# Performance work log

Measured on AMD Instinct MI355X. Metric: run time of the kernel, lower is better.

## Reference

```python
"""Hybrid decoder block with parallel head groups: an S5 diagonal state-space group and a gated DeltaNet group.

Inputs:
  x : (BATCH, SEQ, D_MODEL) float32 residual stream
  p : (DEPTH, BATCH, SEQ, PLE_DIM) float32 per-layer input embeddings
  plus all learned parameters (stacked over DEPTH).
Output:
  (BATCH, SEQ, D_MODEL) float32, after the final RMSNorm.

Per layer: h += W_out [S5(u_s) * silu(z_s) ; GDN(q,k,v) * silu(z_d)] with all branch inputs taken
from one combined input projection of RMSNorm(h); then h += sigmoid(h W_g) * RMSNorm(p[i] W_p).
"""
import math
import jax, jax.numpy as jnp
from jax import lax

D_MODEL = 1024
BATCH = 16
SEQ = 2048
DEPTH = 1

D_MIX = D_MODEL
D_SSM = D_MIX // 2
D_DN = D_MIX - D_SSM
SSM_GROUP = 16
SSM_GROUPS = D_SSM // SSM_GROUP
SSM_STATE = 64
DN_HEAD_DIM = 128
DN_HEADS = D_DN // DN_HEAD_DIM
DN_CONV = 4
DN_CHUNK = 64
PLE_DIM = 256
NORM_EPS = 1e-6

SPLIT_1 = D_SSM
SPLIT_2 = SPLIT_1 + D_SSM
SPLIT_3 = SPLIT_2 + D_DN
SPLIT_4 = SPLIT_3 + D_DN
SPLIT_5 = SPLIT_4 + D_DN
SPLIT_6 = SPLIT_5 + D_DN
SPLIT_7 = SPLIT_6 + DN_HEADS
D_IN_PROJ = SPLIT_7 + DN_HEADS


def rms_norm(x, g):
    xf = x.astype(jnp.float32)
    y = xf * lax.rsqrt(jnp.mean(xf * xf, axis=-1, keepdims=True) + NORM_EPS)
    return (y * g.astype(jnp.float32)).astype(x.dtype)


def l2_normalize(x):
    return x * lax.rsqrt(jnp.sum(x * x, axis=-1, keepdims=True) + NORM_EPS)


def _complex_linear_combine(earlier, later):
    a1r, a1i, b1r, b1i = earlier
    a2r, a2i, b2r, b2i = later
    ar = a2r * a1r - a2i * a1i
    ai = a2r * a1i + a2i * a1r
    br = a2r * b1r - a2i * b1i + b2r
    bi = a2r * b1i + a2i * b1r + b2i
    return (ar, ai, br, bi)


def s5_branch(u, A_re, A_im, B_re, B_im, C_re, C_im, D, log_dt, w_glu, b_glu):
    """S5 MIMO diagonal SSM per group of 16 channels, ZOH discretisation, then GELU + GLU.
    u: (B, L, D_SSM) -> (B, L, D_SSM) float32"""
    f32 = jnp.float32
    bsz, L, _ = u.shape
    uf = u.astype(f32)
    ug = uf.reshape(bsz, L, SSM_GROUPS, SSM_GROUP)
    dt = jnp.exp(log_dt.astype(f32))[:, None]
    lr = A_re.astype(f32)
    li = A_im.astype(f32)
    mag = jnp.exp(lr * dt)
    ang = li * dt
    ab_r = mag * jnp.cos(ang)
    ab_i = mag * jnp.sin(ang)
    den = lr * lr + li * li
    nr = ab_r - 1.0
    ni = ab_i
    cr = (nr * lr + ni * li) / den
    ci = (ni * lr - nr * li) / den
    Br = B_re.astype(f32)
    Bi = B_im.astype(f32)
    bb_r = cr[..., None] * Br - ci[..., None] * Bi
    bb_i = cr[..., None] * Bi + ci[..., None] * Br
    bu_r = jnp.einsum('gph,blgh->blgp', bb_r, ug)
    bu_i = jnp.einsum('gph,blgh->blgp', bb_i, ug)
    a_r = jnp.broadcast_to(ab_r, (1, L) + ab_r.shape)
    a_i = jnp.broadcast_to(ab_i, (1, L) + ab_i.shape)
    _, _, s_r, s_i = lax.associative_scan(_complex_linear_combine, (a_r, a_i, bu_r, bu_i), axis=1)
    y = (jnp.einsum('ghp,blgp->blgh', C_re.astype(f32), s_r)
         - jnp.einsum('ghp,blgp->blgh', C_im.astype(f32), s_i))
    y = y.reshape(bsz, L, D_SSM) + D.astype(f32) * uf
    y = jax.nn.gelu(y)
    y = y * jax.nn.sigmoid(y @ w_glu.astype(f32) + b_glu.astype(f32))
    return y


def causal_depthwise_conv(x, w):
    K, C = w.shape
    return lax.conv_general_dilated(x, w[:, None, :], window_strides=(1,), padding=((K - 1, 0),),
                                    dimension_numbers=('NWC', 'WIO', 'NWC'), feature_group_count=C)


def chunk_gated_delta_rule(q, k, v, g, beta):
    """q,k: (B,L,H,Dk) (q pre-scaled), v: (B,L,H,Dv), g: log decay (B,L,H), beta: (B,L,H).
    Recurrence S_t = exp(g_t) S_{t-1} (I - beta_t k_t k_t^T) + beta_t k_t v_t^T, o_t = S_t^T q_t."""
    f32 = jnp.float32
    bsz, L, H, Dk = q.shape
    Dv = v.shape[-1]
    C = DN_CHUNK
    N = L // C

    def to_chunks(t):
        return t.reshape(bsz, N, C, H, -1).transpose(0, 1, 3, 2, 4)

    q, k, v = to_chunks(q), to_chunks(k), to_chunks(v)
    g = g.reshape(bsz, N, C, H).transpose(0, 1, 3, 2)
    beta = beta.reshape(bsz, N, C, H).transpose(0, 1, 3, 2)
    g = jnp.cumsum(g, axis=-1)
    causal = jnp.tril(jnp.ones((C, C), dtype=bool))
    strict = jnp.tril(jnp.ones((C, C), dtype=bool), k=-1)
    diff = g[..., :, None] - g[..., None, :]
    decay = jnp.where(causal, jnp.exp(jnp.where(causal, diff, 0.0)), 0.0)
    k_beta = k * beta[..., None]
    v_beta = v * beta[..., None]
    lower = jnp.where(strict, jnp.einsum('bnhid,bnhjd->bnhij', k_beta, k) * decay, 0.0)
    tri = lower + jnp.eye(C, dtype=f32)
    rhs = jnp.concatenate([v_beta, k_beta * jnp.exp(g)[..., None]], axis=-1)
    sol = lax.linalg.triangular_solve(tri, rhs, left_side=True, lower=True, unit_diagonal=True)
    u = sol[..., :Dv]
    w = sol[..., Dv:]
    attn_intra = jnp.where(causal, jnp.einsum('bnhid,bnhjd->bnhij', q, k) * decay, 0.0)

    def step(S, inp):
        q_c, k_c, u_c, w_c, g_c, a_c = inp
        v_new = u_c - jnp.einsum('bhck,bhkv->bhcv', w_c, S)
        o = (jnp.einsum('bhck,bhkv->bhcv', q_c * jnp.exp(g_c)[..., None], S)
             + jnp.einsum('bhij,bhjv->bhiv', a_c, v_new))
        g_last = g_c[..., -1]
        k_dec = k_c * jnp.exp(g_last[..., None] - g_c)[..., None]
        S = S * jnp.exp(g_last)[..., None, None] + jnp.einsum('bhck,bhcv->bhkv', k_dec, v_new)
        return S, o

    xs = tuple(jnp.moveaxis(t, 1, 0) for t in (q, k, u, w, g, attn_intra))
    S0 = jnp.zeros((bsz, H, Dk, Dv), dtype=f32)
    _, o = lax.scan(step, S0, xs)
    o = jnp.moveaxis(o, 0, 1).transpose(0, 1, 3, 2, 4).reshape(bsz, L, H, Dv)
    return o


def gated_deltanet_branch(q, k, v, z, b_raw, a_raw, conv_w, A_log, dt_bias, norm_g):
    """Gated DeltaNet head group. q,k,v,z: (B,L,D_DN); b_raw,a_raw: (B,L,DN_HEADS) -> (B,L,D_DN)"""
    f32 = jnp.float32
    bsz, L, _ = q.shape
    qkv = jnp.concatenate([q, k, v], axis=-1).astype(f32)
    qkv = jax.nn.silu(causal_depthwise_conv(qkv, conv_w.astype(f32)))
    q, k, v = jnp.split(qkv, [D_DN, 2 * D_DN], axis=-1)
    q = l2_normalize(q.reshape(bsz, L, DN_HEADS, DN_HEAD_DIM)) * (DN_HEAD_DIM ** -0.5)
    k = l2_normalize(k.reshape(bsz, L, DN_HEADS, DN_HEAD_DIM))
    v = v.reshape(bsz, L, DN_HEADS, DN_HEAD_DIM)
    beta = jax.nn.sigmoid(b_raw.astype(f32))
    g = -jnp.exp(A_log.astype(f32)) * jax.nn.softplus(a_raw.astype(f32) + dt_bias.astype(f32))
    o = chunk_gated_delta_rule(q, k, v, g, beta)
    zf = z.astype(f32).reshape(bsz, L, DN_HEADS, DN_HEAD_DIM)
    o = rms_norm(o, norm_g) * jax.nn.silu(zf)
    return o.reshape(bsz, L, D_DN)


def setup_inputs(seed: int = 0) -> dict:
    key = jax.random.key(seed)
    ks = jax.random.split(key, 24)
    f32 = jnp.float32
    nrm = lambda k, s, sc: jax.random.normal(k, s, f32) * sc
    x = jax.random.normal(ks[0], (BATCH, SEQ, D_MODEL), f32)
    p = jax.random.normal(ks[1], (DEPTH, BATCH, SEQ, PLE_DIM), f32)
    norm_mix_g = 1.0 + nrm(ks[2], (DEPTH, D_MODEL), 0.02)
    w_in = nrm(ks[3], (DEPTH, D_MODEL, D_IN_PROJ), D_MODEL ** -0.5)
    n_idx = jnp.arange(SSM_STATE, dtype=f32)
    ssm_A_re = -0.5 + nrm(ks[4], (DEPTH, SSM_GROUPS, SSM_STATE), 0.01)
    ssm_A_im = math.pi * n_idx + nrm(ks[5], (DEPTH, SSM_GROUPS, SSM_STATE), 0.01)
    ssm_B_re = nrm(ks[6], (DEPTH, SSM_GROUPS, SSM_STATE, SSM_GROUP), (2 * SSM_GROUP) ** -0.5)
    ssm_B_im = nrm(ks[7], (DEPTH, SSM_GROUPS, SSM_STATE, SSM_GROUP), (2 * SSM_GROUP) ** -0.5)
    ssm_C_re = nrm(ks[8], (DEPTH, SSM_GROUPS, SSM_GROUP, SSM_STATE), SSM_STATE ** -0.5)
    ssm_C_im = nrm(ks[9], (DEPTH, SSM_GROUPS, SSM_GROUP, SSM_STATE), SSM_STATE ** -0.5)
    ssm_D = nrm(ks[10], (DEPTH, D_SSM), 1.0)
    ssm_log_dt = jax.random.uniform(ks[11], (DEPTH, SSM_GROUPS), f32, math.log(1e-3), math.log(1e-1))
    ssm_w_glu = nrm(ks[12], (DEPTH, D_SSM, D_SSM), D_SSM ** -0.5)
    ssm_b_glu = nrm(ks[13], (DEPTH, D_SSM), 0.01)
    dn_conv_w = nrm(ks[14], (DEPTH, DN_CONV, 3 * D_DN), DN_CONV ** -0.5)
    dn_A_log = jnp.log(jax.random.uniform(ks[15], (DEPTH, DN_HEADS), f32, 1.0, 16.0))
    dt0 = jnp.exp(jax.random.uniform(ks[16], (DEPTH, DN_HEADS), f32, math.log(1e-3), math.log(1e-1)))
    dn_dt_bias = dt0 + jnp.log(-jnp.expm1(-dt0))
    dn_norm_g = 1.0 + nrm(ks[17], (DEPTH, DN_HEAD_DIM), 0.02)
    w_out = nrm(ks[18], (DEPTH, D_MIX, D_MODEL), D_MIX ** -0.5)
    w_ple_proj = nrm(ks[19], (DEPTH, PLE_DIM, D_MODEL), PLE_DIM ** -0.5)
    ple_norm_g = 1.0 + nrm(ks[20], (DEPTH, D_MODEL), 0.02)
    w_ple_gate = nrm(ks[21], (DEPTH, D_MODEL, D_MODEL), D_MODEL ** -0.5)
    final_norm_g = 1.0 + nrm(ks[22], (D_MODEL,), 0.02)
    return {"x": x, "p": p, "norm_mix_g": norm_mix_g, "w_in": w_in,
            "ssm_A_re": ssm_A_re, "ssm_A_im": ssm_A_im, "ssm_B_re": ssm_B_re, "ssm_B_im": ssm_B_im,
            "ssm_C_re": ssm_C_re, "ssm_C_im": ssm_C_im, "ssm_D": ssm_D, "ssm_log_dt": ssm_log_dt,
            "ssm_w_glu": ssm_w_glu, "ssm_b_glu": ssm_b_glu,
            "dn_conv_w": dn_conv_w, "dn_A_log": dn_A_log, "dn_dt_bias": dn_dt_bias, "dn_norm_g": dn_norm_g,
            "w_out": w_out, "w_ple_proj": w_ple_proj, "ple_norm_g": ple_norm_g, "w_ple_gate": w_ple_gate,
            "final_norm_g": final_norm_g}


def reference(x, p, norm_mix_g, w_in, ssm_A_re, ssm_A_im, ssm_B_re, ssm_B_im, ssm_C_re, ssm_C_im,
              ssm_D, ssm_log_dt, ssm_w_glu, ssm_b_glu, dn_conv_w, dn_A_log, dn_dt_bias, dn_norm_g,
              w_out, w_ple_proj, ple_norm_g, w_ple_gate, final_norm_g):
    h = x
    for i in range(DEPTH):
        a = rms_norm(h, norm_mix_g[i])
        proj = a @ w_in[i]
        u_s, z_s, q, k, v, z_d, b_raw, a_raw = jnp.split(
            proj, [SPLIT_1, SPLIT_2, SPLIT_3, SPLIT_4, SPLIT_5, SPLIT_6, SPLIT_7], axis=-1)
        y_s = s5_branch(u_s, ssm_A_re[i], ssm_A_im[i], ssm_B_re[i], ssm_B_im[i], ssm_C_re[i],
                        ssm_C_im[i], ssm_D[i], ssm_log_dt[i], ssm_w_glu[i], ssm_b_glu[i])
        y_s = y_s * jax.nn.silu(z_s.astype(jnp.float32))
        y_d = gated_deltanet_branch(q, k, v, z_d, b_raw, a_raw, dn_conv_w[i], dn_A_log[i],
                                    dn_dt_bias[i], dn_norm_g[i])
        mix = jnp.concatenate([y_s, y_d], axis=-1).astype(h.dtype) @ w_out[i]
        h = h + mix
        e = rms_norm(p[i] @ w_ple_proj[i], ple_norm_g[i])
        h = h + jax.nn.sigmoid(h @ w_ple_gate[i]) * e
    return rms_norm(h, final_norm_g)
```

## Files before the change

kernel.hip:

```cpp
#include <hip/hip_runtime.h>
#include <hip/hip_cooperative_groups.h>
#include <cstdio>
namespace cg = cooperative_groups;

#ifndef REP0
#define REP0 1
#endif
#ifndef REP1
#define REP1 1
#endif
#ifndef REP2
#define REP2 1
#endif
#ifndef REP3
#define REP3 1
#endif
#ifndef REP4
#define REP4 1
#endif
#ifndef MULTI_LAUNCH
#define MULTI_LAUNCH 0
#endif

typedef _Float16 h16;
// ... 93 lines not shown
    tile[k * 65 + tx] = (n < N) ? W[(size_t)(k0 + k) * N + n] : 0.f;
  }
  __syncthreads();
  for (int r = 0; r < 16; ++r) {
    int n = ty * 16 + r;
    WT[(size_t)(n0 + n) * K + k0 + tx] = (h16)tile[tx * 65 + n];
  }
  __syncthreads();
}

__device__ void ssm_table_item(const Params& p, int g, int d, float* lds) {
  float2* sAp = (float2*)lds;
  float2* sW = sAp + 64;
  const int tid = threadIdx.x;
  h16* KTAB = (h16*)(p.ws + OFF_KTAB);
  h16* ETAB = (h16*)(p.ws + OFF_ETAB);
  h16* FTAB = (h16*)(p.ws + OFF_FTAB);
  float* ALPOW = (float*)(p.ws + OFF_ALPOW);
  float* sBr = lds + 256; float* sBi = sBr + 1024; float* sCr = sBi + 1024; float* sCi = sCr + 16 * 65;
  {
    const float4 vbr = ((const float4*)(p.in[I_BRE] + g * 1024))[tid], vbi = ((const float4*)(p.in[I_BIM] + g * 1024))[tid];
    const float4 vcr = ((const float4*)(p.in[I_CRE] + g * 1024))[tid], vci = ((const float4*)(p.in[I_CIM] + g * 1024))[tid];
    *(float4*)(sBr + tid * 4) = vbr; *(float4*)(sBi + tid * 4) = vbi;
    const int ch = (tid * 4) >> 6, cp = (tid * 4) & 63;
    sCr[ch * 65 + cp] = vcr.x; sCr[ch * 65 + cp + 1] = vcr.y; sCr[ch * 65 + cp + 2] = vcr.z; sCr[ch * 65 + cp + 3] = vcr.w;
    sCi[ch * 65 + cp] = vci.x; sCi[ch * 65 + cp + 1] = vci.y; sCi[ch * 65 + cp + 2] = vci.z; sCi[ch * 65 + cp + 3] = vci.w;
  }
  if (tid < 64) {
    const int pp = tid;
    float lr = p.in[I_ARE][g * 64 + pp], li = p.in[I_AIM][g * 64 + pp], dt = expf(p.in[I_LOGDT][g]);
    float mag = expf(lr * dt), ang = li * dt;
    float abr = mag * cosf(ang), abi = mag * sinf(ang);
    float nr = abr - 1.f, ni = abi, den = lr * lr + li * li;
    float cr = (nr * lr + ni * li) / den, ci = (ni * lr - nr * li) / den;
    float apr = 1.f, api = 0.f;
    for (int k = 0; k < d; ++k) { float t0 = apr * abr - api * abi; api = apr * abi + api * abr; apr = t0; }
    sAp[pp] = make_float2(apr, api);
    sW[pp] = make_float2(apr * cr - api * ci, apr * ci + api * cr);
    if (d == 32) { ALPOW[(g * 64 + pp) * 2] = apr; ALPOW[(g * 64 + pp) * 2 + 1] = api; }
  }
  __syncthreads();
  if (d < 32) {
    {
      const int h = tid >> 4, hp = tid & 15;
      float acc = 0.f;
#pragma unroll 8
      for (int pp = 0; pp < 64; ++pp) {
        float2 W = sW[pp];
        float br = sBr[pp * 16 + hp], bi = sBi[pp * 16 + hp];
        float wbr = W.x * br - W.y * bi, wbi = W.x * bi + W.y * br;
        float cr = sCr[h * 65 + pp], ci = sCi[h * 65 + pp];
        acc += cr * wbr - ci * wbi;
      }
      if (d == 0 && h == hp) acc += p.in[I_D][g * 16 + h];
      KTAB[(size_t)(g * 33 + d + 1) * 256 + h * 16 + hp] = (h16)acc;
      if (d == 0) KTAB[(size_t)(g * 33) * 256 + tid] = (h16)0.f;
    }
    {
      const int i = 31 - d;
#pragma unroll
      for (int r = 0; r < 4; ++r) {
        int idx = tid + 256 * r, pp = idx >> 4, hp = idx & 15;
        float2 W = sW[pp];
        float br = sBr[pp * 16 + hp], bi = sBi[pp * 16 + hp];
        float wbr = W.x * br - W.y * bi, wbi = W.x * bi + W.y * br;
        ETAB[((size_t)g * 128 + pp) * 512 + i * 16 + hp] = (h16)wbr;
        ETAB[((size_t)g * 128 + 64 + pp) * 512 + i * 16 + hp] = (h16)wbi;
      }
    }
  }
  if (d >= 1) {
    const int j = d - 1;
#pragma unroll
    for (int r = 0; r < 4; ++r) {
      int idx = tid + 256 * r, h = idx >> 6, pp = idx & 63;
      float2 Ap = sAp[pp];
      float cr = sCr[h * 65 + pp], ci = sCi[h * 65 + pp];
      float re = cr * Ap.x - ci * Ap.y, im = cr * Ap.y + ci * Ap.x;
      FTAB[((size_t)g * 512 + j * 16 + h) * 128 + pp] = (h16)re;
      FTAB[((size_t)g * 512 + j * 16 + h) * 128 + 64 + pp] = (h16)(-im);
    }
  }
  __syncthreads();
}

__device__ void phase0(const Params& p, unsigned char* smem) {
  const int bid = blockIdx.x, nb = gridDim.x, tid = threadIdx.x, wid = tid >> 6, lane = tid & 63;
  float* tile = (float*)smem;
  for (int t = bid; t < 1440; t += nb) {
    if (t < 800) transpose_w(p.in[I_WIN], 1024, 3080, 3200, (h16*)(p.ws + OFF_WIN), t, tile);
    else if (t < 864) transpose_w(p.in[I_WGLU], 512, 512, 512, (h16*)(p.ws + OFF_WGLU), t - 800, tile);
    else if (t < 1120) transpose_w(p.in[I_WOUT], 1024, 1024, 1024, (h16*)(p.ws + OFF_WOUT), t - 864, tile);
    else if (t < 1184) transpose_w(p.in[I_WPP], 256, 1024, 1024, (h16*)(p.ws + OFF_WPP), t - 1120, tile);
    else transpose_w(p.in[I_WGATE], 1024, 1024, 1024, (h16*)(p.ws + OFF_WGATE), t - 1184, tile);
  }
  for (int it = bid; it < 32 * 33; it += nb) ssm_table_item(p, it / 33, it % 33, (float*)smem);
  {
    h16* A0 = (h16*)((unsigned char*)p.out + OUT_OFF_A0);
    const float* x = p.in[I_X];
    const float4* g4 = (const float4*)p.in[I_NMG];
    for (int row = bid * 4 + wid; row < T_TOK; row += nb * 4) {
      const float4* xr = (const float4*)(x + (size_t)row * 1024);
      float4 v[4];
      float ss = 0.f;
#pragma unroll
      for (int i = 0; i < 4; ++i) {
        v[i] = xr[lane + i * 64];
        ss += v[i].x * v[i].x + v[i].y * v[i].y + v[i].z * v[i].z + v[i].w * v[i].w;
      }
      ss = wave_sum(ss);
      float rstd = rsqrtf(ss * (1.f / 1024.f) + 1e-6f);
#pragma unroll
      for (int i = 0; i < 4; ++i) {
        float4 g = g4[lane + i * 64];
        h16x4 o;
        o[0] = (h16)(v[i].x * rstd * g.x); o[1] = (h16)(v[i].y * rstd * g.y);
        o[2] = (h16)(v[i].z * rstd * g.z); o[3] = (h16)(v[i].w * rstd * g.w);
        *(h16x4*)(A0 + (size_t)row * 1024 + (lane + i * 64) * 4) = o;
      }
    }
  }
  {
    h16* PB = (h16*)(p.ws + OFF_PB);
    const float4* p4 = (const float4*)p.in[I_P];
    const size_t n4 = (size_t)T_TOK * 256 / 4;
    for (size_t i = (size_t)bid * 256 + tid; i < n4; i += (size_t)nb * 256) {
      float4 v = p4[i];
      h16x4 o;
      o[0] = (h16)v.x; o[1] = (h16)v.y; o[2] = (h16)v.z; o[3] = (h16)v.w;
      *(h16x4*)(PB + i * 4) = o;
    }
  }
}

enum { EPI_PROJ = 0, EPI_GLU, EPI_PLE, EPI_OUT, EPI_GATE, EPI_LOCAL };

template <int EPI>
__device__ __forceinline__ void gemm_tile(const Params& p, const h16* __restrict__ A, int lda, const h16* __restrict__ Bt, int ldb,
                                          int K, int brow, int bcol, unsigned char* smem) {
  const int tid = threadIdx.x, wid = tid >> 6, lane = tid & 63, wr = wid >> 1, wc = wid & 1, fr = lane & 15, fq = lane >> 4;
  f32x4 acc[4][4];
#pragma unroll
  for (int m = 0; m < 4; ++m)
#pragma unroll
    for (int n = 0; n < 4; ++n) acc[m][n] = f32x4{0.f, 0.f, 0.f, 0.f};
  const int nk = K / 64;
  const h16* ga[4]; const h16* gb[4];
#pragma unroll
  for (int i = 0; i < 4; ++i) {
    const int L = tid + 256 * i, row = L >> 3, cs = (L & 7) ^ (row & 7);
    ga[i] = A + (size_t)(brow + row) * lda + cs * 8;
    gb[i] = Bt + (size_t)(bcol + row) * ldb + cs * 8;
  }
#define GEMM_STAGE(t_, buf_) do { \
    unsigned char* sa_ = smem + (buf_) * 32768 + tid * 16; \
    _Pragma("unroll") for (int i_ = 0; i_ < 4; ++i_) { \
      __builtin_amdgcn_global_load_lds((const unsigned*)(ga[i_] + (t_) * 64), (unsigned*)(sa_ + i_ * 4096), 16, 0, 0); \
      __builtin_amdgcn_global_load_lds((const unsigned*)(gb[i_] + (t_) * 64), (unsigned*)(sa_ + 16384 + i_ * 4096), 16, 0, 0); \
    } \
  } while (0)
  GEMM_STAGE(0, 0);
  for (int t = 0; t < nk; ++t) {
    asm volatile("s_waitcnt vmcnt(0)" ::: "memory");
    __syncthreads();
    if (t + 1 < nk) GEMM_STAGE(t + 1, (t + 1) & 1);
    const unsigned char* SA = smem + (t & 1) * 32768;
    const unsigned char* SB = SA + 16384;
    h16x8 af[2][4], bf[2][4];
#pragma unroll
    for (int kk = 0; kk < 2; ++kk) {
      const int pos = ((kk * 4 + fq) ^ (fr & 7)) << 4;
#pragma unroll
      for (int m = 0; m < 4; ++m) {
        af[kk][m] = *(const h16x8*)(SA + (wr * 64 + m * 16 + fr) * 128 + pos);
        bf[kk][m] = *(const h16x8*)(SB + (wc * 64 + m * 16 + fr) * 128 + pos);
      }
    }
    __builtin_amdgcn_s_setprio(1);
#pragma unroll
    for (int kk = 0; kk < 2; ++kk)
#pragma unroll
      for (int m = 0; m < 4; ++m)
#pragma unroll
        for (int n = 0; n < 4; ++n) acc[m][n] = MFMA(af[kk][m], bf[kk][n], acc[m][n]);
    __builtin_amdgcn_s_setprio(0);
  }
#undef GEMM_STAGE
  __syncthreads();
  float* CT = (float*)smem;
  const int c4 = tid & 31, col = bcol + c4 * 4, r0 = tid >> 5;
  float4 pre_f[16];
  h16x4 pre_a[16], pre_b[16];
  float4 cst = {0.f, 0.f, 0.f, 0.f};
  if constexpr (EPI == EPI_OUT) {
#pragma unroll
    for (int it = 0; it < 16; ++it) pre_f[it] = *(const float4*)(p.in[I_X] + ((size_t)brow + it * 8 + r0) * 1024 + col);
  } else if constexpr (EPI == EPI_GLU) {
    cst = *(const float4*)(p.in[I_BGLU] + col);
#pragma unroll
    for (int it = 0; it < 16; ++it) {
      const size_t row = (size_t)brow + it * 8 + r0;
      pre_a[it] = *(const h16x4*)((const h16*)((unsigned char*)p.out + OUT_OFF_YPRE) + row * 512 + col);
      pre_b[it] = *(const h16x4*)((const h16*)(p.ws + OFF_PROJ) + row * LDP + 512 + col);
    }
  } else if constexpr (EPI == EPI_GATE) {
    cst = *(const float4*)(p.in[I_PLEG] + col);
#pragma unroll
    for (int it = 0; it < 16; ++it) {
      const size_t row = (size_t)brow + it * 8 + r0;
      pre_a[it] = *(const h16x4*)((const h16*)(p.ws + OFF_EH) + row * 1024 + col);
      pre_b[it] = *(const h16x4*)((const h16*)(p.ws + OFF_PROJ) + row * 1024 + col);
    }
    if (tid < 128) {
      const float4 e0 = *(const float4*)((const float*)(p.ws + OFF_EPART) + ((size_t)brow + tid) * 8);
      const float4 e1 = *(const float4*)((const float*)(p.ws + OFF_EPART) + ((size_t)brow + tid) * 8 + 4);
      ((float*)(smem + 67584))[tid] = rsqrtf((e0.x + e0.y + e0.z + e0.w + e1.x + e1.y + e1.z + e1.w) * (1.f / 1024.f) + 1e-6f);
    }
  }
#pragma unroll
  for (int m = 0; m < 4; ++m)
#pragma unroll
    for (int n = 0; n < 4; ++n)
#pragma unroll
      for (int j = 0; j < 4; ++j) CT[(wr * 64 + m * 16 + fq * 4 + j) * 132 + wc * 64 + n * 16 + fr] = acc[m][n][j];
  __syncthreads();
#pragma unroll
  for (int it = 0; it < 16; ++it) {
    const int rl = it * 8 + r0;
    const size_t row = (size_t)brow + rl;
    const float4 v = *(const float4*)(CT + rl * 132 + c4 * 4);
    if constexpr (EPI == EPI_PROJ) {
      if (bcol < 512) {
        h16x4 o; o[0] = (h16)v.x; o[1] = (h16)v.y; o[2] = (h16)v.z; o[3] = (h16)v.w;
        *(h16x4*)((h16*)(p.ws + OFF_US) + ((size_t)(col >> 4) * T_TOK + row) * 16 + (col & 15)) = o;
      } else if (bcol < 3072) {
        h16x4 o; o[0] = (h16)v.x; o[1] = (h16)v.y; o[2] = (h16)v.z; o[3] = (h16)v.w;
        *(h16x4*)((h16*)(p.ws + OFF_PROJ) + row * LDP + col) = o;
      } else if (c4 < 2) {
        *(float4*)((float*)(p.ws + OFF_AB) + row * 8 + c4 * 4) = v;
      }
    } else if constexpr (EPI == EPI_LOCAL) {
      *(float4*)((float*)(p.ws + OFF_LOCALG) + row * 128 + col) = v;
    } else if constexpr (EPI == EPI_GLU) {
      const h16x4 y = pre_a[it], z = pre_b[it];
      h16x4 o;
      o[0] = (h16)((float)y[0] * sigmoidf_(v.x + cst.x) * siluf_((float)z[0]));
      o[1] = (h16)((float)y[1] * sigmoidf_(v.y + cst.y) * siluf_((float)z[1]));
      o[2] = (h16)((float)y[2] * sigmoidf_(v.z + cst.z) * siluf_((float)z[2]));
      o[3] = (h16)((float)y[3] * sigmoidf_(v.w + cst.w) * siluf_((float)z[3]));
      *(h16x4*)((h16*)(p.ws + OFF_MIXIN) + row * 1024 + col) = o;
    } else if constexpr (EPI == EPI_PLE) {
      h16x4 o; o[0] = (h16)v.x; o[1] = (h16)v.y; o[2] = (h16)v.z; o[3] = (h16)v.w;
      *(h16x4*)((h16*)(p.ws + OFF_EH) + row * 1024 + col) = o;
      float s = v.x * v.x + v.y * v.y + v.z * v.z + v.w * v.w;
      s = sum16(s); s += __shfl_xor(s, 16);
      if (c4 == 0) ((float*)(p.ws + OFF_EPART))[row * 8 + (bcol >> 7)] = s;
    } else if constexpr (EPI == EPI_OUT) {
      const float4 xv = pre_f[it];
      h16x4 o; o[0] = (h16)(xv.x + v.x); o[1] = (h16)(xv.y + v.y); o[2] = (h16)(xv.z + v.z); o[3] = (h16)(xv.w + v.w);
      *(h16x4*)((h16*)(p.ws + OFF_PROJ) + row * 1024 + col) = o;
    } else if constexpr (EPI == EPI_GATE) {
      const float rs = ((const float*)(smem + 67584))[rl];
      const h16x4 eh = pre_a[it], hb = pre_b[it];
      float4 hv;
      hv.x = (float)hb[0] + sigmoidf_(v.x) * ((float)eh[0] * rs * cst.x);
      hv.y = (float)hb[1] + sigmoidf_(v.y) * ((float)eh[1] * rs * cst.y);
      hv.z = (float)hb[2] + sigmoidf_(v.z) * ((float)eh[2] * rs * cst.z);
      hv.w = (float)hb[3] + sigmoidf_(v.w) * ((float)eh[3] * rs * cst.w);
      {
        h16x4 o; o[0] = (h16)hv.x; o[1] = (h16)hv.y; o[2] = (h16)hv.z; o[3] = (h16)hv.w;
        *(h16x4*)((h16*)(p.ws + OFF_MIXIN) + row * 1024 + col) = o;
      }
      float s = hv.x * hv.x + hv.y * hv.y + hv.z * hv.z + hv.w * hv.w;
      s = sum16(s); s += __shfl_xor(s, 16);
      if (c4 == 0) ((float*)(p.ws + OFF_OPART))[row * 8 + (bcol >> 7)] = s;
    }
  }
  __syncthreads();
}

__device__ void ssm_item(const Params& p, int b, int g, unsigned char* smem) {
  float* LOCAL = (float*)smem;
  h16* SPREV = (h16*)(smem + 33792);
  h16* KT = (h16*)(smem + 51200);
  unsigned char* ERING = smem + 33792;
  unsigned char* FRING = smem;
  int tid_ = threadIdx.x;
  asm volatile("" : "+v"(tid_));
  const int tid = tid_, w = tid >> 6, lane = tid & 63, fr = lane & 15, fq = lane >> 4;
  const h16* PROJ = (const h16*)(p.ws + OFF_PROJ);
  const h16* Eg = (const h16*)(p.ws + OFF_ETAB) + (size_t)g * 128 * 512;
  const h16* Kg = (const h16*)(p.ws + OFF_KTAB) + (size_t)g * 33 * 256;
  const h16* Fg = (const h16*)(p.ws + OFF_FTAB) + (size_t)g * 512 * 128;
  const float* ALPOW = (const float*)(p.ws + OFF_ALPOW);
  h16* YPRE = (h16*)((unsigned char*)p.out + OUT_OFF_YPRE);
  const int nchunk = w * 16 + fr;
  const size_t tok0 = (size_t)b * SEQ + (size_t)nchunk * 32;
  h16x8 uf[16];
#pragma unroll
  for (int ks = 0; ks < 16; ++ks) {
    const int i = 2 * ks + (fq >> 1);
    uf[ks] = *(const h16x8*)((const h16*)(p.ws + OFF_US) + ((size_t)g * T_TOK + tok0 + i) * 16 + (fq & 1) * 8);
  }
#pragma unroll
  for (int ks = 0; ks < 16; ++ks) asm volatile("" : "+v"(uf[ks]));
  {
    const float* lg = (const float*)(p.ws + OFF_LOCALG) + ((size_t)g * 1024 + (size_t)b * 64) * 128;
#pragma unroll
    for (int i = 0; i < 8; ++i) {
      const int idx = tid + 256 * i, c = idx >> 5, s4 = idx & 31;
      *(float4*)(LOCAL + c * 132 + s4 * 4) = *(const float4*)(lg + (size_t)c * 128 + s4 * 4);
    }
  }
  {
    h16x8 kt[5];
#pragma unroll
    for (int i = 0; i < 5; ++i) { const int idx = tid + 256 * i; kt[i] = *(const h16x8*)(Kg + (idx < 1056 ? idx : 1055) * 8); }
#pragma unroll
    for (int i = 0; i < 5; ++i) { const int idx = tid + 256 * i; if (idx < 1056) *(h16x8*)(KT + idx * 8) = kt[i]; }
  }
  __syncthreads();
  if (tid < 64) {
    const int pp = tid;
    const float ar = ALPOW[(g * 64 + pp) * 2], ai = ALPOW[(g * 64 + pp) * 2 + 1];
    float sr = 0.f, si = 0.f;
#pragma unroll 1
    for (int c8 = 0; c8 < 8; ++c8) {
      float lr[8], li[8];
#pragma unroll
      for (int k = 0; k < 8; ++k) { lr[k] = LOCAL[(c8 * 8 + k) * 132 + pp]; li[k] = LOCAL[(c8 * 8 + k) * 132 + 64 + pp]; }
#pragma unroll
      for (int k = 0; k < 8; ++k) {
        SPREV[(c8 * 8 + k) * 136 + pp] = (h16)sr;
        SPREV[(c8 * 8 + k) * 136 + 64 + pp] = (h16)si;
        const float nr = ar * sr - ai * si + lr[k];
        const float ni = ar * si + ai * sr + li[k];
        sr = nr; si = ni;
      }
    }
  }
  asm volatile("s_waitcnt vmcnt(0)" ::: "memory");
  __syncthreads();
  h16x8 sf[4];
#pragma unroll
  for (int ks = 0; ks < 4; ++ks) sf[ks] = *(const h16x8*)(SPREV + nchunk * 136 + ks * 32 + fq * 8);
  const h16* fsrc = Fg + (size_t)(tid >> 4) * 128 + (((tid & 15) ^ (tid >> 4)) << 3);
#define F_STAGE(j_) __builtin_amdgcn_global_load_lds((const unsigned*)(fsrc + (size_t)((j_) < 31 ? (j_) : 31) * 16 * 128), \
                                                     (unsigned*)(FRING + ((j_) & 7) * 4096 + tid * 16), 16, 0, 0)
  F_STAGE(0); F_STAGE(1); F_STAGE(2);
#pragma unroll 1
  for (int j = 0; j < 32; ++j) {
    if (j == 0) asm volatile("s_waitcnt vmcnt(2)" ::: "memory");
    else if (j == 1) asm volatile("s_waitcnt vmcnt(3)" ::: "memory");
    else if (j == 2) asm volatile("s_waitcnt vmcnt(4)" ::: "memory");
    else asm volatile("s_waitcnt vmcnt(5)" ::: "memory");
    asm volatile("s_waitcnt lgkmcnt(0)" ::: "memory");
    __builtin_amdgcn_s_barrier();
    asm volatile("" ::: "memory");
    F_STAGE(j + 3);
    asm volatile("" ::: "memory");
    f32x4 acc = {0.f, 0.f, 0.f, 0.f}, acc2 = {0.f, 0.f, 0.f, 0.f};
#pragma unroll
    for (int ks = 0; ks < 16; ++ks) {
      if (2 * ks <= j) {
        const int dd = j - 2 * ks - (fq >> 1) + 1;
        h16x8 a = *(const h16x8*)(KT + dd * 256 + fr * 16 + (fq & 1) * 8);
        if (ks & 1) acc2 = MFMA(a, uf[ks], acc2); else acc = MFMA(a, uf[ks], acc);
      }
    }
    const unsigned char* slot = FRING + (j & 7) * 4096 + fr * 256;
#pragma unroll
    for (int ks = 0; ks < 4; ++ks) {
      h16x8 a = *(const h16x8*)(slot + (((ks * 4 + fq) ^ fr) << 4));
      if (ks & 1) acc2 = MFMA(a, sf[ks], acc2); else acc = MFMA(a, sf[ks], acc);
    }
    h16x4 o;
    o[0] = (h16)gelu_tanh(acc[0] + acc2[0]);
    o[1] = (h16)gelu_tanh(acc[1] + acc2[1]);
    o[2] = (h16)gelu_tanh(acc[2] + acc2[2]);
    o[3] = (h16)gelu_tanh(acc[3] + acc2[3]);
    *(h16x4*)(YPRE + (tok0 + j) * 512 + g * 16 + fq * 4) = o;
    asm volatile("" ::: "memory");
  }
#undef F_STAGE
  asm volatile("s_waitcnt vmcnt(0)" ::: "memory");
  __syncthreads();
}

__device__ void gdn_pre_item(const Params& p, int item, unsigned char* smem) {
  h16* QH = (h16*)smem;
  h16* KH = (h16*)(smem + 17408);
  h16* VH = (h16*)(smem + 34816);
  float* Ld = (float*)(smem + 52224);
  h16* Limg = (h16*)(smem + 56576);
  h16* Dimg = (h16*)(smem + 60672);
  float* sG = (float*)(smem + 69632);
  float* sBeta = (float*)(smem + 69888);
  float* sEG = (float*)(smem + 70144);
  float* sBG = (float*)(smem + 70400);
  float* sEL = (float*)(smem + 70656);
  int tid_ = threadIdx.x;
  asm volatile("" : "+v"(tid_));
  const int tid = tid_, w = tid >> 6, lane = tid & 63, fr = lane & 15, fq = lane >> 4;
  const int c = item & 31, h = (item >> 5) & 3, b = item >> 7;
  const h16* PROJ = (const h16*)(p.ws + OFF_PROJ);
  const float* AB = (const float*)(p.ws + OFF_AB);
  const float* convw = p.in[I_CONVW];
  h16* WPi = (h16*)(p.ws + OFF_WP) + (size_t)item * 64 * 128;
  h16* QGPi = (h16*)(p.ws + OFF_QGP) + (size_t)item * 64 * 128;
  h16* KDTi = (h16*)(p.ws + OFF_KDT) + (size_t)item * 128 * 64;
  h16* UTi = (h16*)(p.ws + OFF_UT) + (size_t)item * 128 * 64;
  h16* ATPi = (h16*)(p.ws + OFF_ATP) + (size_t)item * 64 * 64;
  h16* ZTi = (h16*)((unsigned char*)p.out + OUT_OFF_ZT) + (size_t)item * 128 * 64;
  float* DL = (float*)(p.ws + OFF_DL);
  {
    const h16x8 z8 = {(h16)0.f, (h16)0.f, (h16)0.f, (h16)0.f, (h16)0.f, (h16)0.f, (h16)0.f, (h16)0.f};
    *(h16x8*)(Limg + tid * 8) = z8; *(h16x8*)(Limg + 2048 + tid * 8) = z8;
  }
  {
    const int ch0 = (tid & 15) * 8, t0 = (tid >> 4) * 4;
#pragma unroll 1
    for (int sec = 0; sec < 3; ++sec) {
      const int colbase = 1024 + sec * 512 + h * 128 + ch0;
      h16x8 xr[7];
#pragma unroll
      for (int i = 0; i < 7; ++i) {
        const int ts = c * 64 + t0 - 3 + i;
        h16x8 z8 = {(h16)0.f, (h16)0.f, (h16)0.f, (h16)0.f, (h16)0.f, (h16)0.f, (h16)0.f, (h16)0.f};
        xr[i] = (ts >= 0) ? *(const h16x8*)(PROJ + ((size_t)b * SEQ + ts) * LDP + colbase) : z8;
      }
      float4 wv[4][2];
#pragma unroll
      for (int jj = 0; jj < 4; ++jj) {
        wv[jj][0] = *(const float4*)(convw + jj * 1536 + sec * 512 + h * 128 + ch0);
        wv[jj][1] = *(const float4*)(convw + jj * 1536 + sec * 512 + h * 128 + ch0 + 4);
      }
      h16* dst = (sec == 0 ? QH : (sec == 1 ? KH : VH));
#pragma unroll
      for (int tt = 0; tt < 4; ++tt) {
        float a[8];
#pragma unroll
        for (int e = 0; e < 8; ++e) a[e] = 0.f;
#pragma unroll
        for (int jj = 0; jj < 4; ++jj) {
          const h16x8 xv = xr[tt + jj];
          a[0] += wv[jj][0].x * (float)xv[0]; a[1] += wv[jj][0].y * (float)xv[1]; a[2] += wv[jj][0].z * (float)xv[2]; a[3] += wv[jj][0].w * (float)xv[3];
          a[4] += wv[jj][1].x * (float)xv[4]; a[5] += wv[jj][1].y * (float)xv[5]; a[6] += wv[jj][1].z * (float)xv[6]; a[7] += wv[jj][1].w * (float)xv[7];
        }
        float ss = 0.f;
#pragma unroll
        for (int e = 0; e < 8; ++e) { a[e] = siluf_(a[e]); ss += a[e] * a[e]; }
        float scale = 1.f;
        if (sec < 2) {
          ss = sum16(ss);
          scale = rsqrtf(ss + 1e-6f) * (sec == 0 ? 0.08838834764831845f : 1.f);
        }
        h16x8 o;
#pragma unroll
        for (int e = 0; e < 8; ++e) o[e] = (h16)(a[e] * scale);
        *(h16x8*)(dst + (t0 + tt) * 136 + ch0) = o;
      }
    }
  }
  if (tid < 64) {
    const size_t tok = (size_t)b * SEQ + c * 64 + tid;
    float braw = AB[tok * 8 + h], araw = AB[tok * 8 + 4 + h];
    float beta = 1.f / (1.f + expf(-braw));
    float xx = araw + p.in[I_DTB][h];
    float sp = xx > 20.f ? xx : log1pf(expf(xx));
    float gg = -expf(p.in[I_ALOG][h]) * sp;
#pragma unroll
    for (int o = 1; o < 64; o <<= 1) {
      float v = __shfl_up(gg, o);
      if (lane >= o) gg += v;
    }
    sG[tid] = gg;
    sBeta[tid] = beta;
    const float eg = expf(gg);
    sEG[tid] = eg;
    sBG[tid] = beta * eg;
    sEL[tid] = expf(__shfl(gg, 63) - gg);
  }
  __syncthreads();
  {
    h16x8 ak[4], aq[4];
#pragma unroll
    for (int ks = 0; ks < 4; ++ks) {
      ak[ks] = *(const h16x8*)(KH + (w * 16 + fr) * 136 + ks * 32 + fq * 8);
      aq[ks] = *(const h16x8*)(QH + (w * 16 + fr) * 136 + ks * 32 + fq * 8);
    }
#pragma unroll
    for (int jt = 0; jt < 4; ++jt) {
      const int j = jt * 16 + fr;
      const int pj = perm_pos(j);
      if (jt <= w) {
        f32x4 kk = {0.f, 0.f, 0.f, 0.f}, qk = {0.f, 0.f, 0.f, 0.f};
#pragma unroll
        for (int ks = 0; ks < 4; ++ks) {
          h16x8 bk = *(const h16x8*)(KH + (jt * 16 + fr) * 136 + ks * 32 + fq * 8);
          kk = MFMA(ak[ks], bk, kk);
          qk = MFMA(aq[ks], bk, qk);
        }
        const float Gj = sG[j];
        f32x4 lt;
#pragma unroll
        for (int r = 0; r < 4; ++r) {
          const int i = w * 16 + 4 * fq + r;
          const float e = (i >= j) ? __expf(sG[i] - Gj) : 0.f;
          lt[r] = (i > j) ? sBeta[i] * kk[r] * e : 0.f;
          ATPi[i * 64 + (((pj >> 3) ^ (i & 7)) << 3) + (pj & 7)] = (h16)(qk[r] * e);
        }
        if (jt == w) {
#pragma unroll
          for (int r = 0; r < 4; ++r) Ld[(w * 16 + 4 * fq + r) * 17 + fr] = lt[r];
        } else {
          const int img = (w == 1) ? 0 : (w == 2 ? 1 : (jt < 2 ? 2 : 3));
#pragma unroll
          for (int r = 0; r < 4; ++r) Limg[img * 512 + (4 * fq + r) * 32 + (fr >> 2) * 8 + (fr & 3) + 4 * (jt & 1)] = (h16)(-lt[r]);
        }
      } else {
#pragma unroll
        for (int r = 0; r < 4; ++r) {
          const int i = w * 16 + 4 * fq + r;
          ATPi[i * 64 + (((pj >> 3) ^ (i & 7)) << 3) + (pj & 7)] = (h16)0.f;
        }
      }
    }
  }
  __syncthreads();
  if (lane < 16) {
    float y[16];
#pragma unroll
    for (int i = 0; i < 16; ++i) {
      float s = (i == lane) ? 1.f : 0.f;
#pragma unroll
      for (int k = 0; k < i; ++k) s -= Ld[(w * 16 + i) * 17 + k] * y[k];
      y[i] = s;
    }
#pragma unroll
    for (int i = 0; i < 16; ++i) Dimg[w * 512 + i * 32 + (lane >> 2) * 8 + (lane & 3)] = (h16)y[i];
  }
  __syncthreads();
  f32x4 xs[4][4];
  {
    const h16* SRC = (w < 2) ? VH : KH;
    const float* scl = (w < 2) ? sBeta : sBG;
    const int cbase = (w & 1) * 64;
    h16x8 dA[4], lA[4];
#pragma unroll
    for (int b4 = 0; b4 < 4; ++b4) {
      dA[b4] = *(const h16x8*)(Dimg + b4 * 512 + fr * 32 + fq * 8);
      lA[b4] = *(const h16x8*)(Limg + b4 * 512 + fr * 32 + fq * 8);
    }
    const f32x4 z4 = {0.f, 0.f, 0.f, 0.f};
#pragma unroll
    for (int nt = 0; nt < 4; ++nt) {
      const int col = cbase + nt * 16 + fr;
      f32x4 rb[4];
#pragma unroll
      for (int b4 = 0; b4 < 4; ++b4)
#pragma unroll
        for (int r = 0; r < 4; ++r) rb[b4][r] = (float)SRC[(b4 * 16 + 4 * fq + r) * 136 + col] * scl[b4 * 16 + 4 * fq + r];
      const f32x4 x0 = MFMA(dA[0], pack8(rb[0], z4), z4);
      const f32x4 a1 = MFMA(lA[0], pack8(x0, z4), rb[1]);
      const f32x4 x1 = MFMA(dA[1], pack8(a1, z4), z4);
      const h16x8 x01 = pack8(x0, x1);
      const f32x4 a2 = MFMA(lA[1], x01, rb[2]);
      const f32x4 x2 = MFMA(dA[2], pack8(a2, z4), z4);
      f32x4 a3 = MFMA(lA[2], x01, rb[3]);
      a3 = MFMA(lA[3], pack8(x2, z4), a3);
      const f32x4 x3 = MFMA(dA[3], pack8(a3, z4), z4);
      xs[nt][0] = x0; xs[nt][1] = x1; xs[nt][2] = x2; xs[nt][3] = x3;
      if (w < 2) {
#pragma unroll
        for (int b4 = 0; b4 < 4; ++b4) {
          h16x4 o; o[0] = (h16)xs[nt][b4][0]; o[1] = (h16)xs[nt][b4][1]; o[2] = (h16)xs[nt][b4][2]; o[3] = (h16)xs[nt][b4][3];
          *(h16x4*)(UTi + (size_t)col * 64 + b4 * 16 + 4 * fq) = o;
        }
      }
    }
  }
  __syncthreads();
  if (w >= 2) {
#pragma unroll
    for (int nt = 0; nt < 4; ++nt) {
      const int pos = perm_pos((w & 1) * 64 + nt * 16 + fr);
#pragma unroll
      for (int b4 = 0; b4 < 4; ++b4)
#pragma unroll
        for (int r = 0; r < 4; ++r) VH[(b4 * 16 + 4 * fq + r) * 136 + pos] = (h16)xs[nt][b4][r];
    }
  }
  __syncthreads();
  for (int rr = 0; rr < 4; ++rr) {
    const int idx = tid + 256 * rr, row = idx >> 4, seg = idx & 15;
    *(h16x8*)(WPi + row * 128 + ((seg ^ (row & 15)) << 3)) = *(const h16x8*)(VH + row * 136 + seg * 8);
  }
  {
    const int dv = tid & 127, th = tid >> 7;
    const float gdv = p.in[I_DNG][dv];
    const h16* zp = PROJ + ((size_t)b * SEQ + c * 64 + th * 32) * LDP + 2560 + h * 128 + dv;
    h16 zv[32];
#pragma unroll
    for (int t = 0; t < 32; ++t) zv[t] = zp[(size_t)t * LDP];
#pragma unroll
    for (int t8 = 0; t8 < 4; ++t8) {
      h16x8 v;
#pragma unroll
      for (int e = 0; e < 8; ++e) v[e] = (h16)(siluf_((float)zv[t8 * 8 + e]) * gdv);
      *(h16x8*)(ZTi + (size_t)dv * 64 + th * 32 + t8 * 8) = v;
    }
  }
#pragma unroll 2
  for (int rr = 0; rr < 4; ++rr) {
    const int idx = tid + 256 * rr, t = idx >> 4, cpos = idx & 15, ks = cpos >> 2, q = cpos & 3;
    const h16x4 lo = *(const h16x4*)(QH + t * 136 + ks * 32 + 4 * q);
    const h16x4 hi = *(const h16x4*)(QH + t * 136 + ks * 32 + 16 + 4 * q);
    const float sc = sEG[t];
    h16x8 o;
#pragma unroll
    for (int e = 0; e < 4; ++e) { o[e] = (h16)((float)lo[e] * sc); o[4 + e] = (h16)((float)hi[e] * sc); }
    *(h16x8*)(QGPi + t * 128 + ((cpos ^ (t & 15)) << 3)) = o;
  }
#pragma unroll 2
  for (int rr = 0; rr < 4; ++rr) {
    const int idx = tid + 256 * rr, dk = idx >> 3, cpos = idx & 7, k2 = cpos >> 2, q = cpos & 3;
    h16x8 o;
#pragma unroll
    for (int e = 0; e < 8; ++e) {
      const int t = k2 * 32 + (e < 4 ? 4 * q + e : 16 + 4 * q + (e - 4));
      o[e] = (h16)((float)KH[t * 136 + dk] * sEL[t]);
    }
    *(h16x8*)(KDTi + dk * 64 + ((cpos ^ (dk & 7)) << 3)) = o;
  }
  const float Glast = sG[63];
  if (tid == 0) DL[item] = expf(Glast);
  __syncthreads();
}

template <int NB>
__device__ __forceinline__ void glds_copy(const h16* __restrict__ g, unsigned char* l) {
#pragma unroll
  for (int i = 0; i < NB / 4096; ++i) {
    const int off = threadIdx.x * 16 + i * 4096;
    __builtin_amdgcn_global_load_lds((const unsigned*)((const unsigned char*)g + off), (unsigned*)(l + off), 16, 0, 0);
  }
}
#define RAW_BARRIER() do { asm volatile("s_waitcnt lgkmcnt(0)" ::: "memory"); __builtin_amdgcn_s_barrier(); asm volatile("" ::: "memory"); } while (0)

__device__ void gdn_chain(const Params& p, int bh, unsigned char* smem) {
  const int tid = threadIdx.x, w = tid >> 6, lane = tid & 63, fr = lane & 15, fq = lane >> 4;
  const float* DL = (const float*)(p.ws + OFF_DL);
  const h16* WPb = (const h16*)(p.ws + OFF_WP) + (size_t)bh * 32 * 64 * 128;
  const h16* KDTb = (const h16*)(p.ws + OFF_KDT) + (size_t)bh * 32 * 128 * 64;
  h16* UTb = (h16*)(p.ws + OFF_UT) + (size_t)bh * 32 * 128 * 64;
  h16* SFb = (h16*)((unsigned char*)p.out + OUT_OFF_SF) + (size_t)bh * 32 * 128 * 128;
  f32x4 S[8][2];
#pragma unroll
  for (int i = 0; i < 8; ++i) { S[i][0] = f32x4{0.f, 0.f, 0.f, 0.f}; S[i][1] = f32x4{0.f, 0.f, 0.f, 0.f}; }
  h16x4 uR[4][2];
  const int uoff = (w * 32 + fr) * 64 + fq * 4;
  glds_copy<16384>(WPb, smem); glds_copy<16384>(KDTb, smem + 16384);
#pragma unroll
  for (int mt = 0; mt < 4; ++mt)
#pragma unroll
    for (int nt = 0; nt < 2; ++nt) uR[mt][nt] = *(const h16x4*)(UTb + uoff + nt * 1024 + mt * 16);
  float dl = DL[bh * 32];
  asm volatile("s_waitcnt vmcnt(0)" ::: "memory");
  RAW_BARRIER();
  for (int c = 0; c < 32; ++c) {
    const int cn = (c + 1 < 32) ? c + 1 : 31;
    const unsigned char* LW = smem + (c & 1) * 32768;
    const unsigned char* LK = LW + 16384;
    unsigned char* LWn = smem + ((c + 1) & 1) * 32768;
    f32x4 uf[4][2];
#pragma unroll
    for (int mt = 0; mt < 4; ++mt)
#pragma unroll
      for (int nt = 0; nt < 2; ++nt)
#pragma unroll
        for (int r = 0; r < 4; ++r) uf[mt][nt][r] = (float)uR[mt][nt][r];
    const float dlc = dl;
    asm volatile("" ::: "memory");
    h16x8 sfr[4][2];
// ... 348 lines not shown
```

Measured before the change: 967.9 us.

## Process two S5 chunk steps per loop iteration with deeper F-table prefetch

The S5 chunk kernel loop is unrolled by two, so each iteration computes two output rows and shares the barrier and waitcnt across both. The F-table ring prefetch goes from 3 stages to 6, with two global-to-LDS loads issued per iteration. The LOCAL and KT global loads are also batched before their LDS stores so they overlap. In exchange, register pressure rises from the doubled accumulators and the extra KT read for dd+1, which could lower occupancy, and the loop leaves behind empty leftover blocks.

Result: no change. 959.7 us (-0.8%).

```diff
diff --git a/kernel.hip b/kernel.hip
--- a/kernel.hip
+++ b/kernel.hip
@@ -419,23 +419,20 @@
     const int i = 2 * ks + (fq >> 1);
     uf[ks] = *(const h16x8*)((const h16*)(p.ws + OFF_US) + ((size_t)g * T_TOK + tok0 + i) * 16 + (fq & 1) * 8);
   }
-#pragma unroll
-  for (int ks = 0; ks < 16; ++ks) asm volatile("" : "+v"(uf[ks]));
   {
     const float* lg = (const float*)(p.ws + OFF_LOCALG) + ((size_t)g * 1024 + (size_t)b * 64) * 128;
-#pragma unroll
-    for (int i = 0; i < 8; ++i) {
-      const int idx = tid + 256 * i, c = idx >> 5, s4 = idx & 31;
-      *(float4*)(LOCAL + c * 132 + s4 * 4) = *(const float4*)(lg + (size_t)c * 128 + s4 * 4);
-    }
-  }
-  {
-    h16x8 kt[5];
+    float4 lv[8]; h16x8 kt[5];
+#pragma unroll
+    for (int i = 0; i < 8; ++i) { const int idx = tid + 256 * i; lv[i] = *(const float4*)(lg + (size_t)(idx >> 5) * 128 + (idx & 31) * 4); }
 #pragma unroll
     for (int i = 0; i < 5; ++i) { const int idx = tid + 256 * i; kt[i] = *(const h16x8*)(Kg + (idx < 1056 ? idx : 1055) * 8); }
 #pragma unroll
+    for (int i = 0; i < 8; ++i) { const int idx = tid + 256 * i; *(float4*)(LOCAL + (idx >> 5) * 132 + (idx & 31) * 4) = lv[i]; }
+#pragma unroll
     for (int i = 0; i < 5; ++i) { const int idx = tid + 256 * i; if (idx < 1056) *(h16x8*)(KT + idx * 8) = kt[i]; }
   }
+#pragma unroll
+  for (int ks = 0; ks < 16; ++ks) asm volatile("" : "+v"(uf[ks]));
   __syncthreads();
   if (tid < 64) {
     const int pp = tid;
@@ -464,39 +461,47 @@
   const h16* fsrc = Fg + (size_t)(tid >> 4) * 128 + (((tid & 15) ^ (tid >> 4)) << 3);
 #define F_STAGE(j_) __builtin_amdgcn_global_load_lds((const unsigned*)(fsrc + (size_t)((j_) < 31 ? (j_) : 31) * 16 * 128), \
                                                      (unsigned*)(FRING + ((j_) & 7) * 4096 + tid * 16), 16, 0, 0)
-  F_STAGE(0); F_STAGE(1); F_STAGE(2);
+  F_STAGE(0); F_STAGE(1); F_STAGE(2); F_STAGE(3); F_STAGE(4); F_STAGE(5);
 #pragma unroll 1
-  for (int j = 0; j < 32; ++j) {
-    if (j == 0) asm volatile("s_waitcnt vmcnt(2)" ::: "memory");
-    else if (j == 1) asm volatile("s_waitcnt vmcnt(3)" ::: "memory");
-    else if (j == 2) asm volatile("s_waitcnt vmcnt(4)" ::: "memory");
-    else asm volatile("s_waitcnt vmcnt(5)" ::: "memory");
+  for (int j2 = 0; j2 < 16; ++j2) {
+    const int j = 2 * j2;
+    if (j2 == 0) asm volatile("s_waitcnt vmcnt(4)" ::: "memory");
+    else if (j2 == 1) asm volatile("s_waitcnt vmcnt(6)" ::: "memory");
+    else asm volatile("s_waitcnt vmcnt(8)" ::: "memory");
     asm volatile("s_waitcnt lgkmcnt(0)" ::: "memory");
     __builtin_amdgcn_s_barrier();
     asm volatile("" ::: "memory");
-    F_STAGE(j + 3);
+    F_STAGE(j + 6); F_STAGE(j + 7);
     asm volatile("" ::: "memory");
-    f32x4 acc = {0.f, 0.f, 0.f, 0.f}, acc2 = {0.f, 0.f, 0.f, 0.f};
+    f32x4 acc0 = {0.f, 0.f, 0.f, 0.f}, acc1 = {0.f, 0.f, 0.f, 0.f}, bcc0 = {0.f, 0.f, 0.f, 0.f}, bcc1 = {0.f, 0.f, 0.f, 0.f};
 #pragma unroll
     for (int ks = 0; ks < 16; ++ks) {
       if (2 * ks <= j) {
         const int dd = j - 2 * ks - (fq >> 1) + 1;
-        h16x8 a = *(const h16x8*)(KT + dd * 256 + fr * 16 + (fq & 1) * 8);
-        if (ks & 1) acc2 = MFMA(a, uf[ks], acc2); else acc = MFMA(a, uf[ks], acc);
-      }
-    }
-    const unsigned char* slot = FRING + (j & 7) * 4096 + fr * 256;
+        h16x8 a0 = *(const h16x8*)(KT + dd * 256 + fr * 16 + (fq & 1) * 8);
+        h16x8 a1 = *(const h16x8*)(KT + (dd + 1) * 256 + fr * 16 + (fq & 1) * 8);
+        if (ks & 1) { acc1 = MFMA(a0, uf[ks], acc1); bcc1 = MFMA(a1, uf[ks], bcc1); }
+        else { acc0 = MFMA(a0, uf[ks], acc0); bcc0 = MFMA(a1, uf[ks], bcc0); }
+      }
+    }
+    if (j2 < 15) {
+    }
+    {
+    }
+    const unsigned char* slot0 = FRING + (j & 7) * 4096 + fr * 256;
+    const unsigned char* slot1 = FRING + ((j + 1) & 7) * 4096 + fr * 256;
 #pragma unroll
     for (int ks = 0; ks < 4; ++ks) {
-      h16x8 a = *(const h16x8*)(slot + (((ks * 4 + fq) ^ fr) << 4));
-      if (ks & 1) acc2 = MFMA(a, sf[ks], acc2); else acc = MFMA(a, sf[ks], acc);
-    }
-    h16x4 o;
-    o[0] = (h16)gelu_tanh(acc[0] + acc2[0]);
-    o[1] = (h16)gelu_tanh(acc[1] + acc2[1]);
-    o[2] = (h16)gelu_tanh(acc[2] + acc2[2]);
-    o[3] = (h16)gelu_tanh(acc[3] + acc2[3]);
-    *(h16x4*)(YPRE + (tok0 + j) * 512 + g * 16 + fq * 4) = o;
+      h16x8 a0 = *(const h16x8*)(slot0 + (((ks * 4 + fq) ^ fr) << 4));
+      h16x8 a1 = *(const h16x8*)(slot1 + (((ks * 4 + fq) ^ fr) << 4));
+      if (ks & 1) { acc1 = MFMA(a0, sf[ks], acc1); bcc1 = MFMA(a1, sf[ks], bcc1); }
+      else { acc0 = MFMA(a0, sf[ks], acc0); bcc0 = MFMA(a1, sf[ks], bcc0); }
+    }
+    h16x4 o0, o1;
+#pragma unroll
+    for (int r = 0; r < 4; ++r) { o0[r] = (h16)gelu_tanh(acc0[r] + acc1[r]); o1[r] = (h16)gelu_tanh(bcc0[r] + bcc1[r]); }
+    *(h16x4*)(YPRE + (tok0 + j) * 512 + g * 16 + fq * 4) = o0;
+    *(h16x4*)(YPRE + (tok0 + j + 1) * 512 + g * 16 + fq * 4) = o1;
     asm volatile("" ::: "memory");
   }
 #undef F_STAGE
```
